# Optimization experiments

Measured on AMD Instinct MI355X. Metric: run time of the kernel, lower is better.

Reference implementation:

```python
import math
import jax, jax.numpy as jnp
from jax import lax


D_MODEL = 1024
BATCH = 8
SEQ = 8192
DEPTH = 2

GRID_W = 64
CTX_LEN = 256
N_BRANCH = 4
BR_WIDTH = 256
MLA_HEADS = 4
MLA_NOPE = 64
MLA_ROPE = 32
MLA_V = 64
MLA_Q_LORA = 256
MLA_KV_LORA = 128
GMLP_GROUPS = 4
GMLP_CHUNK = 128
DIFF_HEADS = 4
DIFF_D = 32
DN_HEADS = 4
DN_DK = 64
DN_DV = 64
DN_CONV = 3
DN_CHUNK = 64

Q_BLOCK = 128
ROPE_BASE = 10000.0
LN_EPS = 1e-6
DEEPNORM_ALPHA = (2 * DEPTH) ** 0.25
DEEPNORM_BETA = (8 * DEPTH) ** -0.25

MLA_COLS = MLA_Q_LORA + MLA_KV_LORA + MLA_ROPE
GMLP_COLS = 2 * BR_WIDTH
DIFF_COLS = 3 * DIFF_HEADS * 2 * DIFF_D
DN_COLS = 3 * BR_WIDTH + 4 * DN_HEADS
GATE_COLS = N_BRANCH * BR_WIDTH
IN_COLS = MLA_COLS + GMLP_COLS + DIFF_COLS + DN_COLS + GATE_COLS
IN_SPLITS = [MLA_COLS, MLA_COLS + GMLP_COLS, MLA_COLS + GMLP_COLS + DIFF_COLS,
             MLA_COLS + GMLP_COLS + DIFF_COLS + DN_COLS]


def layer_norm(x):
    xf = x.astype(jnp.float32)
    mu = jnp.mean(xf, -1, keepdims=True)
    var = jnp.mean(jnp.square(xf - mu), -1, keepdims=True)
    return ((xf - mu) * lax.rsqrt(var + LN_EPS)).astype(x.dtype)


def rms_norm(x, g):
    xf = x.astype(jnp.float32)
    return (xf * lax.rsqrt(jnp.mean(xf * xf, -1, keepdims=True) + LN_EPS)).astype(x.dtype) * g


def l2_normalize(x):
    xf = x.astype(jnp.float32)
    return (xf * lax.rsqrt(jnp.sum(xf * xf, -1, keepdims=True) + LN_EPS)).astype(x.dtype)


def axial_angles(n, rot_dim):
    rows = n // GRID_W
    row = jnp.repeat(jnp.arange(rows, dtype=jnp.float32), GRID_W)
    col = jnp.tile(jnp.arange(GRID_W, dtype=jnp.float32), rows)
    axis_dim = rot_dim // 2
    inv_freq = ROPE_BASE ** (-jnp.arange(0, axis_dim, 2, dtype=jnp.float32) / axis_dim)
    return row[:, None] * inv_freq, col[:, None] * inv_freq


def rope_1d(x, ang):
    cos = jnp.cos(ang)[None, :, None, :].astype(x.dtype)
    sin = jnp.sin(ang)[None, :, None, :].astype(x.dtype)
    x1, x2 = jnp.split(x, 2, axis=-1)
    return jnp.concatenate([x1 * cos - x2 * sin, x2 * cos + x1 * sin], -1)


def rope_2d(x, angles):
    ang_row, ang_col = angles
    xr, xc = jnp.split(x, 2, axis=-1)
    return jnp.concatenate([rope_1d(xr, ang_row), rope_1d(xc, ang_col)], -1)


def sweep_query_blocks(fn, *qs):
    b, t = qs[0].shape[:2]
    nb = t // Q_BLOCK
    blocks = tuple(jnp.swapaxes(q.reshape(b, nb, Q_BLOCK, *q.shape[2:]), 0, 1) for q in qs)
    out = lax.map(lambda blk: fn(*blk), blocks)
    return jnp.swapaxes(out, 0, 1).reshape(b, t, *out.shape[3:])


def softmax_probs(q, k, scale):
    s = jnp.einsum('bqhd,bkhd->bhqk', q, k).astype(jnp.float32) * scale
    return jax.nn.softmax(s, axis=-1)


def mla_project(p, q_norm, w_uq, kv_norm, w_ukv, angles):
    b, t = p.shape[:2]
    cq, ckv, kr = jnp.split(p, [MLA_Q_LORA, MLA_Q_LORA + MLA_KV_LORA], -1)
    q = (rms_norm(cq, q_norm) @ w_uq).reshape(b, t, MLA_HEADS, MLA_NOPE + MLA_ROPE)
    q_nope, q_rope = jnp.split(q, [MLA_NOPE], -1)
    kv = (rms_norm(ckv, kv_norm) @ w_ukv).reshape(b, t, MLA_HEADS, MLA_NOPE + MLA_V)
    k_nope, v = jnp.split(kv, [MLA_NOPE], -1)
    kr = kr[:, :, None, :]
    if angles is not None:
        q_rope = rope_2d(q_rope, angles)
        kr = rope_2d(kr, angles)
    q = jnp.concatenate([q_nope, q_rope], -1)
    k = jnp.concatenate([k_nope, jnp.broadcast_to(kr, (b, t, MLA_HEADS, MLA_ROPE))], -1)
    return q, k, v


def mla_branch(px, pc, angles, q_norm, w_uq, kv_norm, w_ukv, need_ctx):
    b, t = px.shape[:2]
    qx, kx, vx = mla_project(px, q_norm, w_uq, kv_norm, w_ukv, angles)
    qc, kc, vc = mla_project(pc, q_norm, w_uq, kv_norm, w_ukv, None)
    scale = (MLA_NOPE + MLA_ROPE) ** -0.5

    def attend(k, v):
        def block(qb):
            p = softmax_probs(qb, k, scale).astype(v.dtype)
            return jnp.einsum('bhqk,bkhd->bqhd', p, v)
        return block

    k_all = jnp.concatenate([kx, kc], 1)
    v_all = jnp.concatenate([vx, vc], 1)
    yx = sweep_query_blocks(attend(k_all, v_all), qx).reshape(b, t, BR_WIDTH)
    yc = sweep_query_blocks(attend(kc, vc), qc).reshape(b, pc.shape[1], BR_WIDTH) if need_ctx else None
    return yx, yc


def gmlp_branch(p, ln_g, w_s, b_s):
    b, t = p.shape[:2]
    z = jax.nn.gelu(p)
    u, v = jnp.split(z, 2, -1)
    v = layer_norm(v) * ln_g
    v = v.reshape(b, t // GMLP_CHUNK, GMLP_CHUNK, GMLP_GROUPS, BR_WIDTH // GMLP_GROUPS)
    v = jnp.einsum('gpq,bnqgc->bnpgc', w_s, v) + b_s.T[:, :, None]
    return u * v.reshape(b, t, BR_WIDTH)


def diff_project(p, angles):
    b, t = p.shape[:2]
    q, k, v = jnp.split(p, [2 * DIFF_HEADS * DIFF_D, 4 * DIFF_HEADS * DIFF_D], -1)
    q = q.reshape(b, t, DIFF_HEADS, 2, DIFF_D)
    k = k.reshape(b, t, DIFF_HEADS, 2, DIFF_D)
    q1, q2, k1, k2 = q[..., 0, :], q[..., 1, :], k[..., 0, :], k[..., 1, :]
    if angles is not None:
        q1, q2, k1, k2 = (rope_2d(a, angles) for a in (q1, q2, k1, k2))
    return q1, q2, k1, k2, v.reshape(b, t, DIFF_HEADS, 2 * DIFF_D)


def diff_branch(px, pc, angles, lq1, lk1, lq2, lk2, norm_g, lam_init, need_ctx):
    b, t = px.shape[:2]
    lam = (jnp.exp(jnp.sum((lq1 * lk1).astype(jnp.float32)))
           - jnp.exp(jnp.sum((lq2 * lk2).astype(jnp.float32))) + lam_init)
    scale = DIFF_D ** -0.5
    q1x, q2x, k1x, k2x, vx = diff_project(px, angles)
    q1c, q2c, k1c, k2c, vc = diff_project(pc, None)

    def attend(k1, k2, v):
        def block(q1b, q2b):
            p = softmax_probs(q1b, k1, scale) - lam * softmax_probs(q2b, k2, scale)
            return jnp.einsum('bhqk,bkhd->bqhd', p.astype(v.dtype), v)
        return block

    def finish(o):
        return (rms_norm(o, norm_g) * (1.0 - lam_init)).reshape(o.shape[0], o.shape[1], BR_WIDTH)

    k1_all = jnp.concatenate([k1x, k1c], 1)
    k2_all = jnp.concatenate([k2x, k2c], 1)
    v_all = jnp.concatenate([vx, vc], 1)
    yx = finish(sweep_query_blocks(attend(k1_all, k2_all, v_all), q1x, q2x))
    yc = finish(sweep_query_blocks(attend(k1c, k2c, vc), q1c, q2c)) if need_ctx else None
    return yx, yc


def short_conv(x, w):
    t = x.shape[1]
    pad = DN_CONV // 2
    xp = jnp.pad(x, ((0, 0), (pad, pad), (0, 0)))
    y = xp[:, 0:t] * w[0]
    for i in range(1, DN_CONV):
        y = y + xp[:, i:i + t] * w[i]
    return y


def dn_prep(p, conv_w, a_log, dt_bias):
    b, t = p.shape[:2]
    qkv, a, bb = jnp.split(p, [3 * BR_WIDTH, 3 * BR_WIDTH + 2 * DN_HEADS], -1)
    qkv = jax.nn.silu(short_conv(qkv, conv_w))
    q, k, v = jnp.split(qkv, 3, -1)
    q = l2_normalize(q.reshape(b, t, DN_HEADS, DN_DK)) * (DN_DK ** -0.5)
    k = l2_normalize(k.reshape(b, t, DN_HEADS, DN_DK))
    v = v.reshape(b, t, DN_HEADS, DN_DV)
    a = a.reshape(b, t, 2, DN_HEADS).astype(jnp.float32)
    bb = bb.reshape(b, t, 2, DN_HEADS).astype(jnp.float32)
    g = -jnp.exp(a_log.astype(jnp.float32)) * jax.nn.softplus(a + dt_bias.astype(jnp.float32))
    beta = jax.nn.sigmoid(bb)
    return q, k, v, g, beta


def gated_delta_chunked(q, k, v, g, beta, s0):
    b, t, h, _ = q.shape
    dv = v.shape[-1]
    n = t // DN_CHUNK

    def chunked(a):
        a = a.astype(jnp.float32).reshape(b, n, DN_CHUNK, h, *a.shape[3:])
        return jnp.moveaxis(a, (1, 3), (0, 2))

    qc, kc, vc, gc, bc = chunked(q), chunked(k), chunked(v), chunked(g), chunked(beta)
    gam = jnp.cumsum(gc, -1)
    idx = jnp.arange(DN_CHUNK)
    incl = idx[:, None] >= idx[None, :]
    strict = idx[:, None] > idx[None, :]
    decay = jnp.exp(jnp.where(incl, gam[..., :, None] - gam[..., None, :], -jnp.inf))
    kb = kc * bc[..., None]
    a_mat = jnp.where(strict, jnp.einsum('nbhid,nbhjd->nbhij', kb, kc) * decay, 0.0)
    m = a_mat + jnp.eye(DN_CHUNK, dtype=jnp.float32)
    u = lax.linalg.triangular_solve(m, vc * bc[..., None], left_side=True, lower=True, unit_diagonal=True)
    w = lax.linalg.triangular_solve(m, kb * jnp.exp(gam)[..., None], left_side=True, lower=True,
                                    unit_diagonal=True)
    qk = jnp.where(incl, jnp.einsum('nbhid,nbhjd->nbhij', qc, kc) * decay, 0.0)
    q_dec = qc * jnp.exp(gam)[..., None]
    k_dec = kc * jnp.exp(gam[..., -1:] - gam)[..., None]
    last = jnp.exp(gam[..., -1])

    def step(s, xs):
        u_i, w_i, qk_i, qd_i, kd_i, last_i = xs
        v_new = u_i - jnp.einsum('bhcd,bhde->bhce', w_i, s)
        o_i = jnp.einsum('bhcd,bhde->bhce', qd_i, s) + jnp.einsum('bhij,bhje->bhie', qk_i, v_new)
        s = s * last_i[..., None, None] + jnp.einsum('bhcd,bhce->bhde', kd_i, v_new)
        return s, o_i

    s, o = lax.scan(step, s0.astype(jnp.float32), (u, w, qk, q_dec, k_dec, last))
    o = jnp.moveaxis(o, (0, 2), (1, 3)).reshape(b, t, h, dv)
    return o, s


def run_direction(q, k, v, g, beta, s0, d):
    if d == 0:
        return gated_delta_chunked(q, k, v, g[:, :, 0], beta[:, :, 0], s0)
    fl = lambda a: jnp.flip(a, 1)
    o, s = gated_delta_chunked(fl(q), fl(k), fl(v), fl(g[:, :, 1]), fl(beta[:, :, 1]), s0)
    return fl(o), s


def deltanet_branch(px, pc, conv_w, a_log, dt_bias, norm_g, need_ctx):
    b, t = px.shape[:2]
    qx, kx, vx, gx, bx = dn_prep(px, conv_w, a_log, dt_bias)
    qc, kc, vc, gcx, bcx = dn_prep(pc, conv_w, a_log, dt_bias)
    s0 = jnp.zeros((b, DN_HEADS, DN_DK, DN_DV), jnp.float32)
    oc_f, sc_f = run_direction(qc, kc, vc, gcx, bcx, s0, 0)
    oc_b, sc_b = run_direction(qc, kc, vc, gcx, bcx, s0, 1)
    ox_f, _ = run_direction(qx, kx, vx, gx, bx, sc_f, 0)
    ox_b, _ = run_direction(qx, kx, vx, gx, bx, sc_b, 1)

    def finish(o):
        return rms_norm(o.astype(px.dtype), norm_g).reshape(o.shape[0], o.shape[1], BR_WIDTH)

# ... rest of the reference not shown
```

## Files before the change

### kernel.hip

```cpp
#include <hip/hip_runtime.h>
#include <hip/hip_cooperative_groups.h>
#include <cstdio>
#include <cstdint>
namespace cg = cooperative_groups;
#ifndef EXP_ATTN2
#define EXP_ATTN2 0
#endif
#ifndef EXP_SCAN2
#define EXP_SCAN2 0
#endif
#ifndef EXP_DNL2
#define EXP_DNL2 0
#endif
#ifndef EXP_SYNC
#define EXP_SYNC 0
#endif
#ifndef EXP_WIN2
#define EXP_WIN2 0
#endif
#ifndef EXP_ROWS2
#define EXP_ROWS2 0
#endif

extern __shared__ __attribute__((aligned(16))) unsigned char lds_raw[];
constexpr int LDS_WIDTAB = 140 * 1024 - 1024;
__device__ __forceinline__ int otid() {
    const unsigned hw = __builtin_amdgcn_s_getreg((5 << 11) | 4) & 63u;
    int w = ((const __attribute__((address_space(3))) int*)lds_raw)[LDS_WIDTAB / 4 + hw];
    w = __builtin_amdgcn_readfirstlane(w);
    unsigned z = 0u; asm volatile("" : "+v"(z));
    int t = (w << 6) | (int)__builtin_amdgcn_mbcnt_hi(~0u, __builtin_amdgcn_mbcnt_lo(~0u, z));
    asm volatile("" : "+v"(t)); return t; }
__device__ __forceinline__ int ogrid() { int t = (int)gridDim.x; asm volatile("" : "+s"(t)); return t; }
__device__ __forceinline__ int obid() { int t = (int)blockIdx.x; asm volatile("" : "+s"(t)); return t; }
namespace pg8 {
#define PG8_LAS __attribute__((address_space(3)))
typedef unsigned short bf16_t;
typedef short bf16x8 __attribute__((ext_vector_type(8)));
typedef float f32x4 __attribute__((ext_vector_type(4)));
typedef unsigned u32x4 __attribute__((ext_vector_type(4)));
constexpr int BM = 256, BK = 64, HALF = 128, HTB = HALF * BK * 2  , STAGE_BYTES = 8 * HTB, NXCD = 8, WGM = 8;

__host__ __device__ __forceinline__ int lds_byte(int r, int c) { const int st = (r >> 4) * 2 + (c >> 5), rr = r & 15, cc = c & 31, ob = rr * 64 + cc * 2; return st * 1024 + (ob ^ (((ob >> 9) & 1) << 5)); }
__host__ __device__ __forceinline__ void stage_rc(int b, int& R, int& C) { const int st = b / 1024, sb = b % 1024, swz = sb ^ (((sb >> 9) & 1) << 5); R = (st >> 1) * 16 + swz / 64; C = (st & 1) * 32 + (swz % 64) / 2; }
__host__ __device__ __forceinline__ int perm32(int rho) { const int n = rho >> 4, i = rho & 15; return 8 * (i >> 2) + 4 * n + (i & 3); }

struct Unit { int pm, pn; };
struct Gemm { const bf16_t* A; const bf16_t* Bt; int M, N, K; };

struct StaticOrder {
    int nM, nN, nwg, G, c;
    __host__ __device__ void init(int M, int N, int G_, int c_) { nM = M / BM; nN = N / BM; nwg = nM * nN; G = G_; c = c_; }
    __host__ __device__ bool next(int i, Unit& u) const {
        const long L = (long)i * G + c; if (L >= nwg) return false;
        int wgid = (int)L; { const int q = nwg / NXCD, r = nwg % NXCD, xcd = wgid % NXCD, off = wgid / NXCD; wgid = (xcd < r ? xcd * (q + 1) : r * (q + 1) + (xcd - r) * q) + off; }
        const int nig = WGM * nN, gid = wgid / nig, fm = gid * WGM, gsz = (nM - fm) < WGM ? (nM - fm) : WGM;
        u.pm = fm + ((wgid % nig) % gsz); u.pn = (wgid % nig) / gsz; return true;
    }
    __device__ __forceinline__ void a_ready(const Unit&) const {}
    __device__ __forceinline__ void done(const Unit&) const {}
};

__device__ __forceinline__ unsigned cvt_pk_bf16(float lo, float hi) { unsigned r; asm volatile("v_cvt_pk_bf16_f32 %0, %1, %2" : "=v"(r) : "v"(lo), "v"(hi)); return r; }
typedef float f32x2 __attribute__((ext_vector_type(2)));
__device__ __forceinline__ f32x2 gelu_pk(f32x2 v) {
    const f32x2 av = __builtin_elementwise_abs(v), d = av * 0.2316418882f + 1.0f;
    f32x2 t; t.x = __builtin_amdgcn_rcpf(d.x); t.y = __builtin_amdgcn_rcpf(d.y);
    f32x2 q = t * 0.5307027145f + (-0.7265760135f); q = q * t + 0.7107068705f; q = q * t + (-0.142248368f); q = q * t + 0.127414796f; q = q * t;
    const f32x2 s = (v * v) * (-0.72134752044f);
    f32x2 e; e.x = __builtin_amdgcn_exp2f(s.x); e.y = __builtin_amdgcn_exp2f(s.y);
    const f32x2 m = v * (q * e), r = v - m;
    f32x2 o; o.x = v.x < 0.f ? m.x : r.x; o.y = v.y < 0.f ? m.y : r.y; return o;
}

template <int ACT  > struct EpiBf16 {
    static constexpr bool PERM = true, AFTER_DRAIN = false; static_assert(ACT == 0 || ACT == 1, "EpiBf16: ACT is 0 (none) or 1 (gelu_pk)");
    bf16_t* O; int ldc; const float* bias; int split_cols; size_t split_stride; float scale0;
    __device__ __forceinline__ void operator()(const f32x4 (&acc)[2][2][4][2], const Unit& u, int wr, int wc, int fr, int fq) const {
        const int row0 = u.pm * BM + wr * 64 + fr; int colt = u.pn * BM; bf16_t* base = O;
        float sc = 1.f; if (split_cols) { const int t = colt / split_cols; base += (size_t)t * split_stride; colt -= t * split_cols; if (t == 0) sc = scale0; }
        const int col0 = colt + wc * 32 + 8 * fq, bcol0 = u.pn * BM + wc * 32 + 8 * fq;
        f32x4 bv[2][2];
#pragma unroll
        for (int bj = 0; bj < 2; ++bj)
#pragma unroll
            for (int n = 0; n < 2; ++n) bv[bj][n] = bias ? *(const f32x4*)(bias + bcol0 + bj * HALF + 4 * n) : (f32x4){0.f, 0.f, 0.f, 0.f};
#pragma unroll
        for (int ai = 0; ai < 2; ++ai)
#pragma unroll
            for (int m = 0; m < 4; ++m) { bf16_t* rowp = base + (size_t)(row0 + ai * HALF + m * 16) * ldc + col0;
#pragma unroll
                for (int bj = 0; bj < 2; ++bj) { f32x4 v0 = acc[ai][bj][m][0] + bv[bj][0], v1 = acc[ai][bj][m][1] + bv[bj][1];
                    if (ACT == 1) { f32x2 a = gelu_pk((f32x2){v0[0], v0[1]}), b = gelu_pk((f32x2){v0[2], v0[3]}), c = gelu_pk((f32x2){v1[0], v1[1]}), d = gelu_pk((f32x2){v1[2], v1[3]});
                        v0 = (f32x4){a.x, a.y, b.x, b.y}; v1 = (f32x4){c.x, c.y, d.x, d.y}; }
                    v0 = v0 * sc; v1 = v1 * sc; u32x4 w; w.x = cvt_pk_bf16(v0[0], v0[1]); w.y = cvt_pk_bf16(v0[2], v0[3]); w.z = cvt_pk_bf16(v1[0], v1[1]); w.w = cvt_pk_bf16(v1[2], v1[3]);
                    *(u32x4*)(rowp + bj * HALF) = w; } }
    }
};
template <class Epi, class Sched, bool ALIGN_EPI = false, bool SP2 = false>
__device__ __forceinline__ void gemm_phase(PG8_LAS unsigned char* lds, const Gemm g, const Sched& S, const Epi& E) {
    const int tid = otid(), wid = __builtin_amdgcn_readfirstlane(tid >> 6), lane = tid & 63, wr = wid >> 2, wc = wid & 3, fr = lane & 15, fq = lane >> 4;
    const int K = g.K, nt = K / BK;
    unsigned voffA[2], voffB[2];
#pragma unroll
// ... 415 lines not shown
          *(GAS u32x2*)(CQN + (size_t)r * 256 + 4 * lane) = o; }
        { const unsigned w = *(const GAS unsigned*)(pa + 256 + 2 * lane); const float a0 = lo2f(w), a1 = hi2f(w);
          const float rs = rsqrtf(wsum(a0 * a0 + a1 * a1, lane) * (1.0f / 128.0f) + LN_EPS);
          const float g0 = P.in[I_KVNORM][l * 128 + 2 * lane], g1 = P.in[I_KVNORM][l * 128 + 2 * lane + 1];
          *(GAS unsigned*)(CKVN + (size_t)r * 128 + 2 * lane) = pk2(a0 * rs * g0, a1 * rs * g1); }
        { const int d = lane & 31; float v = bf2f(pa[384 + d]); const float ot = shx(v, lane, 8);
          if (!ri.isctx) { const int ti = (d >> 4) * 8 + (d & 7); const float cs = RC_[ri.t * 16 + ti], sn = RS_[ri.t * 16 + ti];
              v = (d & 8) ? v * cs + ot * sn : v * cs - ot * sn; }
          if (lane < 32) KR[(size_t)r * 32 + d] = f2bf(v); }
        if (!ri.isctx && do_rope) { GAS bf16_t* pk = PC + (size_t)r * 768 + 256 + 4 * lane; const u32x2 w = *(const GAS u32x2*)pk;
            float a[4] = {lo2f(w.x), hi2f(w.x), lo2f(w.y), hi2f(w.y)}; float o[4];
            const int d0 = (4 * lane) & 31;
#pragma unroll
            for (int e = 0; e < 4; ++e) { const float ot = shx(a[e], lane, 2); const int d = d0 + e, ti = (d >> 4) * 8 + (d & 7);
                const float cs = RC_[ri.t * 16 + ti], sn = RS_[ri.t * 16 + ti]; o[e] = (d & 8) ? a[e] * cs + ot * sn : a[e] * cs - ot * sn; }
            u32x2 ow; ow.x = pk2(o[0], o[1]); ow.y = pk2(o[2], o[3]); *(GAS u32x2*)pk = ow; }
        { const int seqlen = ri.isctx ? CL : SEQ; const bool hasp = ri.t > 0, hasn = ri.t < seqlen - 1;
          const GAS bf16_t* pd = PD + (size_t)r * 768; const GAS float* cw = P.in[I_CONVW] + (size_t)l * 3 * 768;
#pragma unroll
          for (int sec = 0; sec < 3; ++sec) { const int cb = sec * 256 + 4 * lane;
              const u32x2 wc = *(const GAS u32x2*)(pd + cb); u32x2 wp = (u32x2){0u, 0u}, wn = (u32x2){0u, 0u};
              if (hasp) wp = *(const GAS u32x2*)(pd - 768 + cb); if (hasn) wn = *(const GAS u32x2*)(pd + 768 + cb);
              const f32x4 w0 = *(const GAS f32x4*)(cw + cb), w1 = *(const GAS f32x4*)(cw + 768 + cb), w2 = *(const GAS f32x4*)(cw + 1536 + cb);
              float y[4];
              y[0] = lo2f(wp.x) * w0[0] + lo2f(wc.x) * w1[0] + lo2f(wn.x) * w2[0]; y[1] = hi2f(wp.x) * w0[1] + hi2f(wc.x) * w1[1] + hi2f(wn.x) * w2[1];
              y[2] = lo2f(wp.y) * w0[2] + lo2f(wc.y) * w1[2] + lo2f(wn.y) * w2[2]; y[3] = hi2f(wp.y) * w0[3] + hi2f(wc.y) * w1[3] + hi2f(wn.y) * w2[3];
#pragma unroll
              for (int e = 0; e < 4; ++e) y[e] = siluf(y[e]);
              if (sec < 2) { const float ss = gsum16(y[0] * y[0] + y[1] * y[1] + y[2] * y[2] + y[3] * y[3], lane); float sc = rsqrtf(ss + LN_EPS); if (sec == 0) sc *= 0.125f;
#pragma unroll
                  for (int e = 0; e < 4; ++e) y[e] *= sc; }
              u32x2 o; o.x = pk2(y[0], y[1]); o.y = pk2(y[2], y[3]);
              GAS bf16_t* dst = sec == 0 ? DQ : (sec == 1 ? DK : DV); *(GAS u32x2*)(dst + (size_t)r * 256 + 4 * lane) = o; }
          if (lane < 8) { const float a = bf2f(pa[416 + lane]), bb = bf2f(pa[424 + lane]);
              const float xs = a + P.in[I_DTB][l * 8 + lane]; const float sp = xs > 20.f ? xs : __logf(1.0f + __expf(xs));
              GG[(size_t)r * 8 + lane] = -__expf(P.in[I_ALOG][l * 8 + lane]) * sp; BETA[(size_t)r * 8 + lane] = sigmf(bb); } }
    }
}

__device__ __forceinline__ void phase_gmlp(const LAS Params& P, int l, int hf, LAS unsigned char* lds, bool need_ctx) {
    const int tid = otid(), lane = tid & 63, wid = tid >> 6;
    const GAS bf16_t* PB = (const GAS bf16_t*)(P.ws + WS_PB); const GAS bf16_t* PG = (const GAS bf16_t*)(P.ws + WS_PG); GAS bf16_t* Y1 = (GAS bf16_t*)(P.ws + WS_Y) + (size_t)1 * RH * 256;
    const GAS bf16_t* WS_ = (const GAS bf16_t*)(P.ws + WS_WS) + (size_t)l * 4 * 128 * 128;
    LAS bf16_t* VT = (LAS bf16_t*)lds; constexpr int VP = 136;
    const int nunits = need_ctx ? RH / 128 : RX / 128;
    for (int u = obid(); u < nunits; u += ogrid()) {
        const int r0 = u * 128;
        for (int i = 0; i < 16; ++i) { const int q = 16 * wid + i; const GAS bf16_t* pr = PB + (size_t)(r0 + q) * 512 + 256 + 4 * lane;
            const u32x2 w = *(const GAS u32x2*)pr; float v[4] = {gelu_tanh(lo2f(w.x)), gelu_tanh(hi2f(w.x)), gelu_tanh(lo2f(w.y)), gelu_tanh(hi2f(w.y))};
            const float mu = wsum((v[0] + v[1]) + (v[2] + v[3]), lane) * (1.0f / 256.0f);
            float qs = 0.f;
#pragma unroll
            for (int e = 0; e < 4; ++e) { v[e] -= mu; qs += v[e] * v[e]; }
            const float rstd = rsqrtf(wsum(qs, lane) * (1.0f / 256.0f) + LN_EPS);
            const f32x4 g = *(const GAS f32x4*)(P.in[I_GLNG] + l * 256 + 4 * lane);
#pragma unroll
            for (int e = 0; e < 4; ++e) VT[(4 * lane + e) * VP + q] = f2bf(v[e] * rstd * g[e]); }
        __syncthreads();
        f32x4 acc[16];
#pragma unroll
        for (int nt = 0; nt < 16; ++nt) acc[nt] = (f32x4){0.f, 0.f, 0.f, 0.f};
#pragma unroll
        for (int gg = 0; gg < 4; ++gg) { bf16x8 af[4];
#pragma unroll
            for (int s = 0; s < 4; ++s) af[s] = *(const GAS bf16x8*)(WS_ + ((size_t)gg * 128 + 16 * wid + (lane & 15)) * 128 + 32 * s + 8 * (lane >> 4));
#pragma unroll
            for (int n4 = 0; n4 < 4; ++n4) { const int nt = gg * 4 + n4;
#pragma unroll
                for (int s = 0; s < 4; ++s) { const bf16x8 bfr = *(const LAS bf16x8*)(VT + (16 * nt + (lane & 15)) * VP + 32 * s + 8 * (lane >> 4));
                    acc[nt] = __builtin_amdgcn_mfma_f32_16x16x32_bf16(af[s], bfr, acc[nt], 0, 0, 0); } } }
#pragma unroll
        for (int nt = 0; nt < 16; ++nt) { const int gg = nt >> 2, c = 16 * nt + (lane & 15);
#pragma unroll
            for (int rg = 0; rg < 4; ++rg) { const int p = 16 * wid + 4 * (lane >> 4) + rg; const size_t row = (size_t)(r0 + p);
                const float o = acc[nt][rg] + P.in[I_GBS][((size_t)l * 4 + gg) * 128 + p];
                const float uu = gelu_tanh(bf2f(PB[row * 512 + c])); const float gate = siluf(bf2f(PG[row * 1024 + 256 + c]));
                Y1[row * 256 + c] = f2bf(uu * o * gate); } }
        __syncthreads();
    }
}

__device__ __forceinline__ int dn_perm(int x) { return (x & 32) + 8 * ((x >> 2) & 3) + 4 * ((x >> 4) & 1) + (x & 3); }
__device__ __forceinline__ void phase_dn_local(const LAS Params& P, int hf, LAS unsigned char* lds) {
    const int tid = otid(), lane = tid & 63, wid = tid >> 6;
    constexpr int BP = 72, AP = 68;
    LAS bf16_t* sqb = (LAS bf16_t*)lds; LAS bf16_t* skb = sqb + 64 * BP; LAS bf16_t* svb = skb + 64 * BP;
    LAS float* sAT = (LAS float*)(svb + 64 * BP);
    LAS float* sX = sAT + 64 * AP;
    LAS float* sgam = sX + 64 * 128; LAS float* sbeta = sgam + 64; LAS float* seg = sbeta + 64;
    const GAS bf16_t* DQ = (const GAS bf16_t*)(P.ws + WS_DQ); const GAS bf16_t* DK = (const GAS bf16_t*)(P.ws + WS_DK); const GAS bf16_t* DV = (const GAS bf16_t*)(P.ws + WS_DV);
    const GAS float* GG = (const GAS float*)(P.ws + WS_GB); const GAS float* BETA = (const GAS float*)(P.ws + WS_GB_BETA); GAS float* LAST = (GAS float*)(P.ws + WS_GB_LAST);
    for (int task = obid(); task < NCH * 8; task += ogrid()) {
        const int ch = task >> 3, h = (task >> 1) & 3, d = task & 1;
        const int rc0 = ch * 64; const size_t tile = ((size_t)(d * NCH + ch) * 4 + h) * 4096;
        GAS bf16_t* Wt = (GAS bf16_t*)(P.ws + WS_DW) + tile; GAS bf16_t* UTt = (GAS bf16_t*)(P.ws + WS_DUT) + tile; GAS bf16_t* QKt = (GAS bf16_t*)(P.ws + WS_DQK) + tile;
        GAS bf16_t* QDt = (GAS bf16_t*)(P.ws + WS_DQD) + tile; GAS bf16_t* KDTt = (GAS bf16_t*)(P.ws + WS_DKDT) + tile;
        { const int i = tid >> 3, c8 = (tid & 7) * 8; const size_t row = (size_t)(rc0 + (d ? 63 - i : i)); const size_t off = row * 256 + h * 64 + c8;
          *(LAS u32x4*)(sqb + i * BP + c8) = *(const GAS u32x4*)(DQ + off); *(LAS u32x4*)(skb + i * BP + c8) = *(const GAS u32x4*)(DK + off); *(LAS u32x4*)(svb + i * BP + c8) = *(const GAS u32x4*)(DV + off); }
        if (tid < 64) { const size_t row = (size_t)(rc0 + (d ? 63 - tid : tid)); float g = GG[row * 8 + d * 4 + h];
#pragma unroll
            for (int o = 1; o < 64; o <<= 1) { const float t = __int_as_float(__builtin_amdgcn_ds_bpermute(((lane - o) & 63) << 2, __float_as_int(g))); if (lane >= o) g += t; }
            sgam[tid] = g; seg[tid] = __expf(g); sbeta[tid] = BETA[row * 8 + d * 4 + h];
            if (tid == 63) LAST[(d * NCH + ch) * 4 + h] = __expf(g); }
        __syncthreads();
        for (int job = wid; job < 26; job += 8) {
            const bool iskk = job < 10; int mt, nt;
            if (iskk) { const int t = job; mt = t < 1 ? 0 : (t < 3 ? 1 : (t < 6 ? 2 : 3)); nt = t - (mt * (mt + 1)) / 2; } else { const int t = job - 10; mt = t >> 2; nt = t & 3; }
            f32x4 acc = (f32x4){0.f, 0.f, 0.f, 0.f};
            if (mt >= nt) {
                const LAS bf16_t* ab = (iskk ? skb : sqb) + (16 * mt + (lane & 15)) * BP + 8 * (lane >> 4); const LAS bf16_t* bb = skb + (16 * nt + (lane & 15)) * BP + 8 * (lane >> 4);
#pragma unroll
                for (int s2 = 0; s2 < 2; ++s2) acc = __builtin_amdgcn_mfma_f32_16x16x32_bf16(*(const LAS bf16x8*)(ab + 32 * s2), *(const LAS bf16x8*)(bb + 32 * s2), acc, 0, 0, 0);
            }
            const int j = 16 * nt + (lane & 15); const float gj = sgam[j];
#pragma unroll
            for (int rg = 0; rg < 4; ++rg) { const int i = 16 * mt + 4 * (lane >> 4) + rg; const float dec = j <= i ? __expf(sgam[i] - gj) : 0.f;
                if (iskk) sAT[j * AP + i] = j < i ? sbeta[i] * acc[rg] * dec : 0.f;
                else QKt[i * 64 + dn_perm(j)] = f2bf(acc[rg] * dec); }
        }
        {
          const int i = tid >> 3, j0 = (tid & 7) * 8; const int p0 = dn_perm(j0); const float egi = seg[i];
          const u32x4 qw = *(const LAS u32x4*)(sqb + i * BP + j0);
          u32x2 x0, x1; x0.x = pk2(lo2f(qw.x) * egi, hi2f(qw.x) * egi); x0.y = pk2(lo2f(qw.y) * egi, hi2f(qw.y) * egi); x1.x = pk2(lo2f(qw.z) * egi, hi2f(qw.z) * egi); x1.y = pk2(lo2f(qw.w) * egi, hi2f(qw.w) * egi);
          *(GAS u32x2*)(QDt + i * 64 + p0) = x0; *(GAS u32x2*)(QDt + i * 64 + p0 + 8) = x1;
          const int dk = i; const float gl = sgam[63]; float kd[8];
#pragma unroll
          for (int jj = 0; jj < 8; ++jj) kd[jj] = bf2f(skb[(j0 + jj) * BP + dk]) * __expf(gl - sgam[j0 + jj]);
          u32x2 y0, y1; y0.x = pk2(kd[0], kd[1]); y0.y = pk2(kd[2], kd[3]); y1.x = pk2(kd[4], kd[5]); y1.y = pk2(kd[6], kd[7]);
          *(GAS u32x2*)(KDTt + dk * 64 + p0) = y0; *(GAS u32x2*)(KDTt + dk * 64 + p0 + 8) = y1; }
        __syncthreads();
        if (tid < 128) {
            const int col = tid & 63; const bool isw = tid >= 64;
#pragma unroll 1
            for (int b = 0; b < 4; ++b) {
                float acc[16];
#pragma unroll
                for (int r = 0; r < 16; ++r) { const int i = 16 * b + r; acc[r] = isw ? bf2f(skb[i * BP + col]) * sbeta[i] * seg[i] : bf2f(svb[i * BP + col]) * sbeta[i]; }
#pragma unroll 4
                for (int j = 0; j < 16 * b; ++j) { const float xj = sX[j * 128 + tid];
#pragma unroll
                    for (int r4 = 0; r4 < 4; ++r4) { const f32x4 av = *(const LAS f32x4*)(sAT + j * AP + 16 * b + 4 * r4);
                        acc[4 * r4] -= av[0] * xj; acc[4 * r4 + 1] -= av[1] * xj; acc[4 * r4 + 2] -= av[2] * xj; acc[4 * r4 + 3] -= av[3] * xj; } }
#pragma unroll
                for (int jj = 0; jj < 16; ++jj) { const float x = acc[jj]; sX[(16 * b + jj) * 128 + tid] = x;
#pragma unroll
                    for (int r4 = jj / 4; r4 < 4; ++r4) { const f32x4 av = *(const LAS f32x4*)(sAT + (16 * b + jj) * AP + 16 * b + 4 * r4);
#pragma unroll
                        for (int e2 = 0; e2 < 4; ++e2) if (4 * r4 + e2 > jj) acc[4 * r4 + e2] -= av[e2] * x; } }
            }
        }
        __syncthreads();
        { const int i = tid >> 3, c8 = (tid & 7) * 8;
          u32x4 w; w.x = pk2(sX[(c8) * 128 + i], sX[(c8 + 1) * 128 + i]); w.y = pk2(sX[(c8 + 2) * 128 + i], sX[(c8 + 3) * 128 + i]);
          w.z = pk2(sX[(c8 + 4) * 128 + i], sX[(c8 + 5) * 128 + i]); w.w = pk2(sX[(c8 + 6) * 128 + i], sX[(c8 + 7) * 128 + i]);
          *(GAS u32x4*)(UTt + i * 64 + c8) = w;
          const LAS float* xr = sX + i * 128 + 64 + c8; const int p0 = dn_perm(c8);
          u32x2 y0, y1; y0.x = pk2(xr[0], xr[1]); y0.y = pk2(xr[2], xr[3]); y1.x = pk2(xr[4], xr[5]); y1.y = pk2(xr[6], xr[7]);
          *(GAS u32x2*)(Wt + i * 64 + p0) = y0; *(GAS u32x2*)(Wt + i * 64 + p0 + 8) = y1; }
        __syncthreads();
    }
}

__device__ __forceinline__ bf16x8 pack_b(const f32x4& a, const f32x4& b) {
    union { u32x4 u; bf16x8 v; } t; t.u.x = pk2(a[0], a[1]); t.u.y = pk2(a[2], a[3]); t.u.z = pk2(b[0], b[1]); t.u.w = pk2(b[2], b[3]); return t.v; }
__device__ __forceinline__ int scan_chunk(int step, int bl, int d) { return step < 4 ? (RX >> 6) + bl * 4 + (d ? 3 - step : step) : bl * 128 + (d ? 127 - (step - 4) : (step - 4)); }
__device__ __forceinline__ void dn_scan_wg(const LAS Params& P, LAS unsigned char* lds, int chain) {
    const int tid = otid(), lane = tid & 63, wid = __builtin_amdgcn_readfirstlane(tid >> 6);
    const int d = chain & 1, h = (chain >> 1) & 3, bl = chain >> 3;
    constexpr int STG = 40960;
    const GAS unsigned char* arr0 = P.ws + WS_DW;
    const GAS float* LAST = (const GAS float*)(P.ws + WS_GB_LAST);
    GAS bf16_t* O = (GAS bf16_t*)(P.ws + (d ? WS_OB : WS_OF));
#define SCAN_ISSUE(step_) do { const int ch_ = scan_chunk((step_), bl, d); const size_t tb_ = (((size_t)(d * NCH + ch_) * 4 + h) * 4096) * 2; const int so_ = ((step_) % 3) * STG; \
        _Pragma("unroll") for (int k_ = 0; k_ < 10; ++k_) { const int j_ = (wid - 4) * 10 + k_, a_ = j_ >> 3, i_ = j_ & 7; const int p_ = i_ * 64 + lane, r_ = p_ >> 3, c_ = (p_ & 7) ^ (r_ & 7); \
            __builtin_amdgcn_global_load_lds((const GAS unsigned*)(arr0 + (size_t)a_ * 2 * UB + tb_ + r_ * 128 + c_ * 16), (LAS unsigned*)(lds + so_ + a_ * 8192 + i_ * 1024), 16, 0, 0); } } while (0)
    if (wid >= 4) { SCAN_ISSUE(0); SCAN_ISSUE(1); asm volatile("s_waitcnt vmcnt(10)" ::: "memory"); }
    f32x4 S[4];
#pragma unroll
    for (int t = 0; t < 4; ++t) S[t] = (f32x4){0.f, 0.f, 0.f, 0.f};
    const int fr = lane & 15, fg = lane >> 4, sl = wid & 3;
    float last_n = LAST[(d * NCH + scan_chunk(0, bl, d)) * 4 + h];
    for (int step = 0; step < 132; ++step) {
        asm volatile("s_waitcnt lgkmcnt(0)" ::: "memory"); __builtin_amdgcn_s_barrier(); asm volatile("" ::: "memory");
        if (wid >= 4) {
            if (step + 2 < 132) { SCAN_ISSUE(step + 2); asm volatile("s_waitcnt vmcnt(10)" ::: "memory"); }
            else asm volatile("s_waitcnt vmcnt(0)" ::: "memory");
        } else {
            const int ch = scan_chunk(step, bl, d);
            const float last = last_n; if (step + 1 < 132) last_n = LAST[(d * NCH + scan_chunk(step + 1, bl, d)) * 4 + h];
            const LAS unsigned char* sb = lds + (step % 3) * STG;
#define SCAN_A(arr_, mt_, s_) (*(const LAS bf16x8*)(sb + (arr_) * 8192 + (16 * (mt_) + fr) * 128 + (((4 * (s_) + fg) ^ (fr & 7)) << 4)))
            bf16x8 Sb[2]; Sb[0] = pack_b(S[0], S[1]); Sb[1] = pack_b(S[2], S[3]);
            f32x4 vn[4];
#pragma unroll
            for (int mt = 0; mt < 4; ++mt) { f32x4 a = (f32x4){0.f, 0.f, 0.f, 0.f};
#pragma unroll
                for (int s = 0; s < 2; ++s) a = __builtin_amdgcn_mfma_f32_16x16x32_bf16(SCAN_A(0, mt, s), Sb[s], a, 0, 0, 0);
                const int ur = 16 * sl + fr; const u32x2 uw = *(const LAS u32x2*)(sb + 8192 + ur * 128 + (((2 * mt + (fg >> 1)) ^ (ur & 7)) << 4) + 8 * (fg & 1));
                vn[mt][0] = lo2f(uw.x) - a[0]; vn[mt][1] = hi2f(uw.x) - a[1]; vn[mt][2] = lo2f(uw.y) - a[2]; vn[mt][3] = hi2f(uw.y) - a[3]; }
            bf16x8 vb[2]; vb[0] = pack_b(vn[0], vn[1]); vb[1] = pack_b(vn[2], vn[3]);
#pragma unroll
            for (int mt = 0; mt < 4; ++mt) { f32x4 o = (f32x4){0.f, 0.f, 0.f, 0.f};
#pragma unroll
                for (int s = 0; s < 2; ++s) { o = __builtin_amdgcn_mfma_f32_16x16x32_bf16(SCAN_A(3, mt, s), Sb[s], o, 0, 0, 0); o = __builtin_amdgcn_mfma_f32_16x16x32_bf16(SCAN_A(2, mt, s), vb[s], o, 0, 0, 0); }
#pragma unroll
                for (int rg = 0; rg < 4; ++rg) { const int c = 16 * mt + 4 * fg + rg; const size_t row = (size_t)(ch * 64 + (d ? 63 - c : c));
                    O[row * 256 + h * 64 + 16 * sl + fr] = f2bf(o[rg]); } }
#pragma unroll
            for (int mt = 0; mt < 4; ++mt) { f32x4 a = S[mt] * last;
#pragma unroll
                for (int s = 0; s < 2; ++s) a = __builtin_amdgcn_mfma_f32_16x16x32_bf16(SCAN_A(4, mt, s), vb[s], a, 0, 0, 0);
                S[mt] = a; }
#undef SCAN_A
        }
    }
#undef SCAN_ISSUE
    asm volatile("s_waitcnt vmcnt(0) lgkmcnt(0)" ::: "memory");
}

typedef short v4i16_t __attribute__((ext_vector_type(4)));
__device__ __forceinline__ s16x4 tr_read(const LAS bf16_t* p) { return __builtin_bit_cast(s16x4, __builtin_amdgcn_ds_read_tr16_b64_v4i16((LAS v4i16_t*)p)); }

template <bool DIFF>
__device__ __forceinline__ void attn_pass(const LAS Params& P, LAS unsigned char* lds, int bl, int head, int map, int r0, bool isctx, int tq0, f32x16 (&O)[2]) {
    constexpr int DQK = DIFF ? 32 : 96, NKS = DQK / 16, KP = DQK + 8, VP = 72;
    constexpr int KBUF = 64 * KP * 2, VBUF = 64 * VP * 2, BUF = KBUF + VBUF;
    const int tid = otid(), lane = tid & 63, wid = tid >> 6, r32 = lane & 31, hh = lane >> 5;
    const float scale = (DIFF ? 0.17677669529663687f : 0.10206207261596575f) * LOG2E;
    const GAS bf16_t* PC = (const GAS bf16_t*)(P.ws + WS_PC); const GAS bf16_t* Qm = (const GAS bf16_t*)(P.ws + WS_Q); const GAS bf16_t* KV = (const GAS bf16_t*)(P.ws + WS_KV); const GAS bf16_t* KR = (const GAS bf16_t*)(P.ws + WS_KR);
    const GAS float* RC_ = (const GAS float*)(P.ws + WS_ROPE); const GAS float* RS_ = RC_ + SEQ * 16;
    bf16x8 qf[NKS];
    { const int qrow = r0 + 32 * wid + r32; const int tq = tq0 + 32 * wid + r32;
      const GAS bf16_t* qp = DIFF ? PC + (size_t)qrow * 768 + (head * 2 + map) * 32 : Qm + (size_t)qrow * 512 + head * 96;
#pragma unroll
      for (int ks = 0; ks < NKS; ++ks) { const u32x4 w = *(const GAS u32x4*)(qp + 16 * ks + 8 * hh);
          float v[8] = {lo2f(w.x), hi2f(w.x), lo2f(w.y), hi2f(w.y), lo2f(w.z), hi2f(w.z), lo2f(w.w), hi2f(w.w)};
          if (ks >= NKS - 2) { const int half = ks - (NKS - 2);
#pragma unroll
              for (int j = 0; j < 8; ++j) { const float ot = shx(v[j], lane, 32);
                  if (!isctx) { const float cs = RC_[tq * 16 + half * 8 + j], sn = RS_[tq * 16 + half * 8 + j]; v[j] = hh ? v[j] * cs + ot * sn : v[j] * cs - ot * sn; } } }
          union { u32x4 u; bf16x8 b; } t; t.u.x = pk2(v[0] * scale, v[1] * scale); t.u.y = pk2(v[2] * scale, v[3] * scale); t.u.z = pk2(v[4] * scale, v[5] * scale); t.u.w = pk2(v[6] * scale, v[7] * scale);
          qf[ks] = t.b; } }
    O[0] = (f32x16)(0.f); O[1] = (f32x16)(0.f);
// ... 239 lines not shown
            const unsigned tg = og / nx;
            if (og + 1u == (tg + 1u) * nx) xb_add(&bar[XB_TOPGEN], 1u);
            else XB_SPIN(xb_ld(&bar[XB_TOPGEN]) == tg, bar);
            __builtin_amdgcn_fence(__ATOMIC_ACQUIRE, "agent");
            xb_add(&bar[XB_XGEN(b.x)], 1u);
            asm volatile("s_waitcnt vmcnt(0)" ::: "memory");
        } else {
            XB_SPIN(xb_ld(&bar[XB_XGEN(b.x)]) == gen, bar);
            __builtin_amdgcn_fence(__ATOMIC_ACQUIRE, "agent");
            asm volatile("s_waitcnt vmcnt(0)" ::: "memory");
        }
    }
    __syncthreads();
}

constexpr int CW_BAR = 8192;
__device__ __forceinline__ void grid_bar(const LAS Params& P, LAS unsigned char* lds) {
    XcdBarrier b; b.bar = (unsigned*)(P.ws + WS_CTR) + CW_BAR; b.x = xb_xcc_id(); b.st = (volatile LAS unsigned*)(lds + LDS_BYTES - 32);
    xcd_barrier(b);
}
__global__ void __launch_bounds__(NTH, 2) fwd_megakernel(HostParams Pk) {
    LAS unsigned char* lds0 = (LAS unsigned char*)lds_raw;
    { const unsigned hw = __builtin_amdgcn_s_getreg((5 << 11) | 4) & 63u; if ((threadIdx.x & 63) == 0) ((LAS int*)lds0)[LDS_WIDTAB / 4 + hw] = (int)(threadIdx.x >> 6); }
    __syncthreads();
    cg::grid_group grid = cg::this_grid();
    LAS Params* PL = (LAS Params*)(lds0 + LDS_BYTES - 512);
    if (threadIdx.x < sizeof(Params) / 8) ((LAS unsigned long long*)PL)[threadIdx.x] = ((const GAS unsigned long long*)&Pk)[threadIdx.x];
    __syncthreads();
    const LAS Params& P0 = *PL;
    if (threadIdx.x < 2) ((volatile LAS unsigned*)(lds0 + LDS_BYTES - 32))[threadIdx.x] = 0u;
    __syncthreads();
    (void)xcd_barrier_post((unsigned*)(P0.ws + WS_CTR) + CW_BAR, (volatile LAS unsigned*)(lds0 + LDS_BYTES - 32));
    phase0(P0, lds0);
    grid.sync();
#pragma unroll 1
    for (int it = 0; it < 2 * NLAYER; ++it) {
        int l = it >> 1, hf = it & 1; asm volatile("" : "+s"(l), "+s"(hf));
        LAS unsigned char* lds = lds0; asm volatile("" : "+s"(lds));
        const LAS Params& P = *(LAS Params*)(lds + LDS_BYTES - 512);
        const bool need_ctx = l < NLAYER - 1;
        {
            phase_h(P, l, hf);
            grid_bar(P, lds);
#if EXP_SYNC
            for (int q = 0; q < 10; ++q) grid_bar(P, lds);
#endif
            { Gemm g{(const bf16_t*)(P.ws + WS_H), (const bf16_t*)(P.ws + WS_WIN) + (size_t)l * NIN * 1024, RH, NIN, 1024}; StaticOrder S; S.init(RH, NIN, ogrid(), obid()); EpiWin E{P.ws};
              pg8::gemm_phase<EpiWin, StaticOrder, true, true>(lds, g, S, E);
#if EXP_WIN2
              __syncthreads(); pg8::gemm_phase<EpiWin, StaticOrder, true, true>(lds, g, S, E);
#endif
 }
            grid_bar(P, lds);
            phase_prep_rows(P, l, hf);
            phase_gmlp(P, l, hf, lds, need_ctx);
#if EXP_ROWS2
            phase_prep_rows(P, l, hf, false);
            phase_gmlp(P, l, hf, lds, need_ctx);
            phase_h(P, l, hf);
#endif
            grid_bar(P, lds);
            { Gemm g{(const bf16_t*)(P.ws + WS_CQN), (const bf16_t*)(P.ws + WS_WUQ) + (size_t)l * 512 * 256, RH, 512, 256}; StaticOrder S; S.init(RH, 512, ogrid(), obid()); EpiPlain E{(GAS bf16_t*)(P.ws + WS_Q), 512};
              pg8::gemm_phase<EpiPlain, StaticOrder, true, true>(lds, g, S, E); }
            { Gemm g{(const bf16_t*)(P.ws + WS_CKVN), (const bf16_t*)(P.ws + WS_WUKV) + (size_t)l * 512 * 128, RH, 512, 128}; StaticOrder S; S.init(RH, 512, ogrid(), obid()); EpiPlain E{(GAS bf16_t*)(P.ws + WS_KV), 512};
              pg8::gemm_phase<EpiPlain, StaticOrder, true, true>(lds, g, S, E); }
            __syncthreads();
            phase_dn_local(P, hf, lds);
#if EXP_DNL2
            __syncthreads(); phase_dn_local(P, hf, lds);
#endif
            grid_bar(P, lds);
            phase_attn(P, lds, l, hf, need_ctx, (l * 2 + hf) * 512);
            grid_bar(P, lds);
#if EXP_ATTN2
            phase_attn(P, lds, l, hf, need_ctx, (l * 2 + hf) * 512 + 256, false);
            grid_bar(P, lds);
#endif
            const int mrows = need_ctx ? RH : RX;
            phase_dn_finish(P, l, mrows);
#if EXP_ROWS2
            phase_dn_finish(P, l, mrows);
#endif
#pragma unroll 1
            for (int i = 0; i < 4; ++i) {
                { Gemm g{(const bf16_t*)(P.ws + WS_Y) + (size_t)i * RH * 256, (const bf16_t*)(P.ws + WS_WBR) + ((size_t)l * 4 + i) * 1024 * 256, mrows, 1024, 256}; StaticOrder S; S.init(mrows, 1024, ogrid(), obid());
                  EpiPlain E{(GAS bf16_t*)(P.ws + WS_BI), 1024};
                  pg8::gemm_phase<EpiPlain, StaticOrder, true, true>(lds, g, S, E); }
                grid_bar(P, lds);
                { Gemm g{(const bf16_t*)(P.ws + WS_H), (const bf16_t*)(P.ws + WS_WG) + ((size_t)l * 4 + i) * 1024 * 1024, mrows, 1024, 1024}; StaticOrder S; S.init(mrows, 1024, ogrid(), obid());
                  EpiGate E{(const GAS bf16_t*)(P.ws + WS_BI), (GAS bf16_t*)(P.ws + WS_ACC), i == 0 ? 1 : 0};
                  pg8::gemm_phase<EpiGate, StaticOrder, true, true>(lds, g, S, E); }
                grid_bar(P, lds);
            }
            { Gemm g{(const bf16_t*)(P.ws + WS_ACC), (const bf16_t*)(P.ws + WS_WOUT) + (size_t)l * 1024 * 1024, mrows, 1024, 1024}; StaticOrder S; S.init(mrows, 1024, ogrid(), obid());
              EpiOut E{l == 0 ? P.in[I_X] : P.out, l == 0 ? P.in[I_CTX] : (const GAS float*)(P.ws + WS_CTX1), P.out, (GAS float*)(P.ws + WS_CTX1), (const GAS float*)(P.ws + WS_MOD) + (size_t)l * 9 * 3072, hf};
              pg8::gemm_phase<EpiOut, StaticOrder, true, true>(lds, g, S, E); }
            grid_bar(P, lds);
            phase_ln_out(P, l, hf, mrows);
        }
    }
}

extern "C" void kernel_launch(void* const* d_in, const int* in_sizes, int n_in, void* d_out, int out_size, void* d_ws, size_t ws_size, hipStream_t stream) {
    static int grid_blocks = 0;
    if (!grid_blocks) {
        int dev = 0, cus = 0, per_cu = 0;
        (void)hipGetDevice(&dev);
        (void)hipDeviceGetAttribute(&cus, hipDeviceAttributeMultiprocessorCount, dev);
        (void)hipFuncSetAttribute((const void*)fwd_megakernel, hipFuncAttributeMaxDynamicSharedMemorySize, LDS_BYTES);
        (void)hipOccupancyMaxActiveBlocksPerMultiprocessor(&per_cu, fwd_megakernel, NTH, LDS_BYTES);
        if (per_cu < 1) per_cu = 1;
        grid_blocks = cus * 1;
    }
    HostParams p{};
    for (int i = 0; i < 28; ++i) p.in[i] = (const float*)d_in[i];
    p.out = (float*)d_out; p.ws = (unsigned char*)d_ws;
    (void)hipMemsetAsync(d_ws, 0, 64 * 1024, stream);
    void* args[] = {&p};
    hipError_t e = hipLaunchCooperativeKernel((void*)fwd_megakernel, dim3(grid_blocks), dim3(NTH), args, LDS_BYTES, stream);
    if (e != hipSuccess) fprintf(stderr, "cooperative launch failed: %s (grid %d)\n", hipGetErrorString(e), grid_blocks);
}
```

Measured before the change: 11.17 ms.

## Pipeline DeltaNet local chunk prep with triangular solve via warp specialization

```diff
diff --git a/kernel.hip b/kernel.hip
--- a/kernel.hip
+++ b/kernel.hip
@@ -20,6 +20,9 @@
 #endif
 #ifndef EXP_ROWS2
 #define EXP_ROWS2 0
+#endif
+#ifndef EXP_GATE2
+#define EXP_GATE2 0
 #endif
 
 extern __shared__ __attribute__((aligned(16))) unsigned char lds_raw[];
@@ -601,57 +604,56 @@
 
 __device__ __forceinline__ int dn_perm(int x) { return (x & 32) + 8 * ((x >> 2) & 3) + 4 * ((x >> 4) & 1) + (x & 3); }
 __device__ __forceinline__ void phase_dn_local(const LAS Params& P, int hf, LAS unsigned char* lds) {
-    const int tid = otid(), lane = tid & 63, wid = tid >> 6;
+    const int tid = otid(), lane = tid & 63, wid = __builtin_amdgcn_readfirstlane(tid >> 6);
     constexpr int BP = 72, AP = 68;
-    LAS bf16_t* sqb = (LAS bf16_t*)lds; LAS bf16_t* skb = sqb + 64 * BP; LAS bf16_t* svb = skb + 64 * BP;
-    LAS float* sAT = (LAS float*)(svb + 64 * BP);
-    LAS float* sX = sAT + 64 * AP;
-    LAS float* sgam = sX + 64 * 128; LAS float* sbeta = sgam + 64; LAS float* seg = sbeta + 64;
+    constexpr int OFF_T = 0, SZ_T = 3 * 64 * BP * 2, OFF_A = 2 * SZ_T, SZ_A = 64 * AP * 4, OFF_X = OFF_A + 2 * SZ_A, OFF_G = OFF_X + 64 * 128 * 4, SZ_G = 3 * 64 * 4;
+    static_assert(OFF_G + 2 * SZ_G <= 140 * 1024 - 1024, "dn_local LDS map");
+    LAS float* sX = (LAS float*)(lds + OFF_X);
     const GAS bf16_t* DQ = (const GAS bf16_t*)(P.ws + WS_DQ); const GAS bf16_t* DK = (const GAS bf16_t*)(P.ws + WS_DK); const GAS bf16_t* DV = (const GAS bf16_t*)(P.ws + WS_DV);
     const GAS float* GG = (const GAS float*)(P.ws + WS_GB); const GAS float* BETA = (const GAS float*)(P.ws + WS_GB_BETA); GAS float* LAST = (GAS float*)(P.ws + WS_GB_LAST);
-    for (int task = obid(); task < NCH * 8; task += ogrid()) {
-        const int ch = task >> 3, h = (task >> 1) & 3, d = task & 1;
-        const int rc0 = ch * 64; const size_t tile = ((size_t)(d * NCH + ch) * 4 + h) * 4096;
-        GAS bf16_t* Wt = (GAS bf16_t*)(P.ws + WS_DW) + tile; GAS bf16_t* UTt = (GAS bf16_t*)(P.ws + WS_DUT) + tile; GAS bf16_t* QKt = (GAS bf16_t*)(P.ws + WS_DQK) + tile;
-        GAS bf16_t* QDt = (GAS bf16_t*)(P.ws + WS_DQD) + tile; GAS bf16_t* KDTt = (GAS bf16_t*)(P.ws + WS_DKDT) + tile;
-        { const int i = tid >> 3, c8 = (tid & 7) * 8; const size_t row = (size_t)(rc0 + (d ? 63 - i : i)); const size_t off = row * 256 + h * 64 + c8;
-          *(LAS u32x4*)(sqb + i * BP + c8) = *(const GAS u32x4*)(DQ + off); *(LAS u32x4*)(skb + i * BP + c8) = *(const GAS u32x4*)(DK + off); *(LAS u32x4*)(svb + i * BP + c8) = *(const GAS u32x4*)(DV + off); }
-        if (tid < 64) { const size_t row = (size_t)(rc0 + (d ? 63 - tid : tid)); float g = GG[row * 8 + d * 4 + h];
-#pragma unroll
-            for (int o = 1; o < 64; o <<= 1) { const float t = __int_as_float(__builtin_amdgcn_ds_bpermute(((lane - o) & 63) << 2, __float_as_int(g))); if (lane >= o) g += t; }
-            sgam[tid] = g; seg[tid] = __expf(g); sbeta[tid] = BETA[row * 8 + d * 4 + h];
-            if (tid == 63) LAST[(d * NCH + ch) * 4 + h] = __expf(g); }
-        __syncthreads();
-        for (int job = wid; job < 26; job += 8) {
-            const bool iskk = job < 10; int mt, nt;
-            if (iskk) { const int t = job; mt = t < 1 ? 0 : (t < 3 ? 1 : (t < 6 ? 2 : 3)); nt = t - (mt * (mt + 1)) / 2; } else { const int t = job - 10; mt = t >> 2; nt = t & 3; }
-            f32x4 acc = (f32x4){0.f, 0.f, 0.f, 0.f};
-            if (mt >= nt) {
-                const LAS bf16_t* ab = (iskk ? skb : sqb) + (16 * mt + (lane & 15)) * BP + 8 * (lane >> 4); const LAS bf16_t* bb = skb + (16 * nt + (lane & 15)) * BP + 8 * (lane >> 4);
-#pragma unroll
-                for (int s2 = 0; s2 < 2; ++s2) acc = __builtin_amdgcn_mfma_f32_16x16x32_bf16(*(const LAS bf16x8*)(ab + 32 * s2), *(const LAS bf16x8*)(bb + 32 * s2), acc, 0, 0, 0);
-            }
-            const int j = 16 * nt + (lane & 15); const float gj = sgam[j];
-#pragma unroll
-            for (int rg = 0; rg < 4; ++rg) { const int i = 16 * mt + 4 * (lane >> 4) + rg; const float dec = j <= i ? __expf(sgam[i] - gj) : 0.f;
-                if (iskk) sAT[j * AP + i] = j < i ? sbeta[i] * acc[rg] * dec : 0.f;
-                else QKt[i * 64 + dn_perm(j)] = f2bf(acc[rg] * dec); }
-        }
-        {
-          const int i = tid >> 3, j0 = (tid & 7) * 8; const int p0 = dn_perm(j0); const float egi = seg[i];
-          const u32x4 qw = *(const LAS u32x4*)(sqb + i * BP + j0);
-          u32x2 x0, x1; x0.x = pk2(lo2f(qw.x) * egi, hi2f(qw.x) * egi); x0.y = pk2(lo2f(qw.y) * egi, hi2f(qw.y) * egi); x1.x = pk2(lo2f(qw.z) * egi, hi2f(qw.z) * egi); x1.y = pk2(lo2f(qw.w) * egi, hi2f(qw.w) * egi);
-          *(GAS u32x2*)(QDt + i * 64 + p0) = x0; *(GAS u32x2*)(QDt + i * 64 + p0 + 8) = x1;
-          const int dk = i; const float gl = sgam[63]; float kd[8];
-#pragma unroll
-          for (int jj = 0; jj < 8; ++jj) kd[jj] = bf2f(skb[(j0 + jj) * BP + dk]) * __expf(gl - sgam[j0 + jj]);
-          u32x2 y0, y1; y0.x = pk2(kd[0], kd[1]); y0.y = pk2(kd[2], kd[3]); y1.x = pk2(kd[4], kd[5]); y1.y = pk2(kd[6], kd[7]);
-          *(GAS u32x2*)(KDTt + dk * 64 + p0) = y0; *(GAS u32x2*)(KDTt + dk * 64 + p0 + 8) = y1; }
-        __syncthreads();
-        if (tid < 128) {
+    const int ntask = (NCH * 8 - obid() + ogrid() - 1) / ogrid();
+#define DNL_S1(task_, bs_) do { const int ch = (task_) >> 3, h = ((task_) >> 1) & 3, d = (task_) & 1, rc0 = ch * 64, u = tid - 128; \
+        LAS bf16_t* tb = (LAS bf16_t*)(lds + OFF_T + (bs_) * SZ_T); LAS float* sg = (LAS float*)(lds + OFF_G + (bs_) * SZ_G); \
+        _Pragma("unroll") for (int k = 0; k < 4; ++k) { const int c = u + 384 * k, ten = c >> 9, rem = c & 511, i = rem >> 3, c8 = (rem & 7) * 8; \
+            const size_t off = (size_t)(rc0 + (d ? 63 - i : i)) * 256 + h * 64 + c8; const GAS bf16_t* src = ten == 0 ? DQ : (ten == 1 ? DK : DV); \
+            *(LAS u32x4*)(tb + ten * 64 * BP + i * BP + c8) = *(const GAS u32x4*)(src + off); } \
+        if (wid == 2) { const size_t row = (size_t)(rc0 + (d ? 63 - lane : lane)); float g = GG[row * 8 + d * 4 + h]; \
+            _Pragma("unroll") for (int o = 1; o < 64; o <<= 1) { const float tt = __int_as_float(__builtin_amdgcn_ds_bpermute(((lane - o) & 63) << 2, __float_as_int(g))); if (lane >= o) g += tt; } \
+            sg[lane] = g; sg[64 + lane] = BETA[row * 8 + d * 4 + h]; sg[128 + lane] = __expf(g); \
+            if (lane == 63) LAST[(d * NCH + ch) * 4 + h] = __expf(g); } } while (0)
+#define DNL_S2(task_, bs_) do { const int ch = (task_) >> 3, h = ((task_) >> 1) & 3, d = (task_) & 1, u = tid - 128; const size_t tile = ((size_t)(d * NCH + ch) * 4 + h) * 4096; \
+        GAS bf16_t* QKt = (GAS bf16_t*)(P.ws + WS_DQK) + tile; GAS bf16_t* QDt = (GAS bf16_t*)(P.ws + WS_DQD) + tile; GAS bf16_t* KDTt = (GAS bf16_t*)(P.ws + WS_DKDT) + tile; \
+        const LAS bf16_t* sqb = (const LAS bf16_t*)(lds + OFF_T + (bs_) * SZ_T); const LAS bf16_t* skb = sqb + 64 * BP; \
+        LAS float* sAT = (LAS float*)(lds + OFF_A + (bs_) * SZ_A); const LAS float* sgam = (const LAS float*)(lds + OFF_G + (bs_) * SZ_G); const LAS float* sbeta = sgam + 64; const LAS float* seg = sgam + 128; \
+        for (int job = wid - 2; job < 26; job += 6) { \
+            const bool iskk = job < 10; int mt, nt; \
+            if (iskk) { const int q = job; mt = q < 1 ? 0 : (q < 3 ? 1 : (q < 6 ? 2 : 3)); nt = q - (mt * (mt + 1)) / 2; } else { const int q = job - 10; mt = q >> 2; nt = q & 3; } \
+            f32x4 acc = (f32x4){0.f, 0.f, 0.f, 0.f}; \
+            if (mt >= nt) { \
+                const LAS bf16_t* ab = (iskk ? skb : sqb) + (16 * mt + (lane & 15)) * BP + 8 * (lane >> 4); const LAS bf16_t* bb = skb + (16 * nt + (lane & 15)) * BP + 8 * (lane >> 4); \
+                _Pragma("unroll") for (int s2 = 0; s2 < 2; ++s2) acc = __builtin_amdgcn_mfma_f32_16x16x32_bf16(*(const LAS bf16x8*)(ab + 32 * s2), *(const LAS bf16x8*)(bb + 32 * s2), acc, 0, 0, 0); } \
+            const int j = 16 * nt + (lane & 15); const float gj = sgam[j]; \
+            _Pragma("unroll") for (int rg = 0; rg < 4; ++rg) { const int i = 16 * mt + 4 * (lane >> 4) + rg; const float dec = j <= i ? __expf(sgam[i] - gj) : 0.f; \
+                if (iskk) sAT[j * AP + i] = j < i ? sbeta[i] * acc[rg] * dec : 0.f; \
+                else QKt[i * 64 + dn_perm(j)] = f2bf(acc[rg] * dec); } } \
+        for (int it = u; it < 512; it += 384) { const int i = it >> 3, j0 = (it & 7) * 8; const int p0 = dn_perm(j0); const float egi = seg[i]; \
+          const u32x4 qw = *(const LAS u32x4*)(sqb + i * BP + j0); \
+          u32x2 x0, x1; x0.x = pk2(lo2f(qw.x) * egi, hi2f(qw.x) * egi); x0.y = pk2(lo2f(qw.y) * egi, hi2f(qw.y) * egi); x1.x = pk2(lo2f(qw.z) * egi, hi2f(qw.z) * egi); x1.y = pk2(lo2f(qw.w) * egi, hi2f(qw.w) * egi); \
+          *(GAS u32x2*)(QDt + i * 64 + p0) = x0; *(GAS u32x2*)(QDt + i * 64 + p0 + 8) = x1; \
+          const int dk = i; const float gl = sgam[63]; float kd[8]; \
+          _Pragma("unroll") for (int jj = 0; jj < 8; ++jj) kd[jj] = bf2f(skb[(j0 + jj) * BP + dk]) * __expf(gl - sgam[j0 + jj]); \
+          u32x2 y0, y1; y0.x = pk2(kd[0], kd[1]); y0.y = pk2(kd[2], kd[3]); y1.x = pk2(kd[4], kd[5]); y1.y = pk2(kd[6], kd[7]); \
+          *(GAS u32x2*)(KDTt + dk * 64 + p0) = y0; *(GAS u32x2*)(KDTt + dk * 64 + p0 + 8) = y1; } } while (0)
+    if (ntask > 0) { if (wid >= 2) DNL_S1(obid(), 0); __syncthreads(); if (wid >= 2) DNL_S2(obid(), 0); __syncthreads(); }
+    for (int n = 0; n < ntask; ++n) {
+        const int task = obid() + n * ogrid(), cur = n & 1, nxt = cur ^ 1; const bool has_next = n + 1 < ntask; const int tnext = task + ogrid();
+        if (wid < 2) {
+            const LAS bf16_t* skb = (const LAS bf16_t*)(lds + OFF_T + cur * SZ_T) + 64 * BP; const LAS bf16_t* svb = skb + 64 * BP;
+            const LAS float* sAT = (const LAS float*)(lds + OFF_A + cur * SZ_A); const LAS float* sbeta = (const LAS float*)(lds + OFF_G + cur * SZ_G) + 64; const LAS float* seg = sbeta + 64;
             const int col = tid & 63; const bool isw = tid >= 64;
 #pragma unroll 1
             for (int b = 0; b < 4; ++b) {
+                if (b == 2) __syncthreads();
                 float acc[16];
 #pragma unroll
                 for (int r = 0; r < 16; ++r) { const int i = 16 * b + r; acc[r] = isw ? bf2f(skb[i * BP + col]) * sbeta[i] * seg[i] : bf2f(svb[i * BP + col]) * sbeta[i]; }
@@ -667,9 +669,15 @@
 #pragma unroll
                         for (int e2 = 0; e2 < 4; ++e2) if (4 * r4 + e2 > jj) acc[4 * r4 + e2] -= av[e2] * x; } }
             }
+        } else {
+            if (has_next) DNL_S1(tnext, nxt);
+            __syncthreads();
+            if (has_next) DNL_S2(tnext, nxt);
         }
         __syncthreads();
-        { const int i = tid >> 3, c8 = (tid & 7) * 8;
+        { const int ch = task >> 3, h = (task >> 1) & 3, d = task & 1; const size_t tile = ((size_t)(d * NCH + ch) * 4 + h) * 4096;
+          GAS bf16_t* Wt = (GAS bf16_t*)(P.ws + WS_DW) + tile; GAS bf16_t* UTt = (GAS bf16_t*)(P.ws + WS_DUT) + tile;
+          const int i = tid >> 3, c8 = (tid & 7) * 8;
           u32x4 w; w.x = pk2(sX[(c8) * 128 + i], sX[(c8 + 1) * 128 + i]); w.y = pk2(sX[(c8 + 2) * 128 + i], sX[(c8 + 3) * 128 + i]);
           w.z = pk2(sX[(c8 + 4) * 128 + i], sX[(c8 + 5) * 128 + i]); w.w = pk2(sX[(c8 + 6) * 128 + i], sX[(c8 + 7) * 128 + i]);
           *(GAS u32x4*)(UTt + i * 64 + c8) = w;
@@ -678,6 +686,8 @@
           *(GAS u32x2*)(Wt + i * 64 + p0) = y0; *(GAS u32x2*)(Wt + i * 64 + p0 + 8) = y1; }
         __syncthreads();
     }
+#undef DNL_S1
+#undef DNL_S2
 }
 
 __device__ __forceinline__ bf16x8 pack_b(const f32x4& a, const f32x4& b) {
@@ -1083,7 +1093,7 @@
             phase_dn_finish(P, l, mrows);
 #endif
 #pragma unroll 1
-            for (int i = 0; i < 4; ++i) {
+            for (int i8 = 0; i8 < (EXP_GATE2 ? 8 : 4); ++i8) { const int i = i8 & 3;
                 { Gemm g{(const bf16_t*)(P.ws + WS_Y) + (size_t)i * RH * 256, (const bf16_t*)(P.ws + WS_WBR) + ((size_t)l * 4 + i) * 1024 * 256, mrows, 1024, 256}; StaticOrder S; S.init(mrows, 1024, ogrid(), obid());
                   EpiPlain E{(GAS bf16_t*)(P.ws + WS_BI), 1024};
                   pg8::gemm_phase<EpiPlain, StaticOrder, true, true>(lds, g, S, E); }
```

Measured after the change: 10.88 ms. 1.03x faster.
